# Optimization experiments

Hardware: AMD Instinct MI355X
Metric: run time of the kernel (lower is better)

## Reference

```python
import math
import jax, jax.numpy as jnp
from jax import lax

D_MODEL = 2048
BATCH = 1
SEQ = 16384
DEPTH = 1
DEC_BATCH = 16
DEC_SEQ = 16
PAST_LEN = 1024

CHUNK = 64
Q_BLOCK = 128
N_HEADS_A = 16
HEAD_DIM_A = 128
IDX_HEADS = 16
IDX_DIM = 64
TOPK_MAX = 256
REL_BUCKETS = 32
REL_MAX_DIST = 128
N_HEADS_B = 16
QK_NOPE_DIM = 128
ROPE_DIM = 64
V_DIM_B = 128
Q_LORA = 512
KV_LORA = 256
ROPE_THETA = 10000.0
MLA_SCALE = (QK_NOPE_DIM + ROPE_DIM) ** -0.5
A_SCALE = HEAD_DIM_A ** -0.5
D_FF = 4 * D_MODEL
EPS = 1e-6
NEG_INF = -1e30
COL_SIZES = (N_HEADS_A * HEAD_DIM_A, N_HEADS_A * HEAD_DIM_A, N_HEADS_A * HEAD_DIM_A,
             IDX_HEADS * IDX_DIM, IDX_DIM, IDX_HEADS,
             Q_LORA, KV_LORA, ROPE_DIM,
             D_MODEL, D_MODEL)
IN_COLS = sum(COL_SIZES)


def rmsnorm(x, g):
    xf = x.astype(jnp.float32)
    y = xf * lax.rsqrt(jnp.mean(xf * xf, axis=-1, keepdims=True) + EPS)
    return (y * g.astype(jnp.float32)).astype(x.dtype)


def split_cols(z):
    outs, off = [], 0
    for n in COL_SIZES:
        outs.append(z[..., off:off + n])
        off += n
    return outs


def rope(x, pos):
    half = ROPE_DIM // 2
    inv_freq = jnp.power(ROPE_THETA, -jnp.arange(half, dtype=jnp.float32) / half)
    ang = pos.astype(jnp.float32)[:, None] * inv_freq[None, :]
    shp = (ang.shape[0],) + (1,) * (x.ndim - 3) + (half,)
    cos = jnp.cos(ang).reshape(shp)
    sin = jnp.sin(ang).reshape(shp)
    x1 = x[..., :half].astype(jnp.float32)
    x2 = x[..., half:].astype(jnp.float32)
    return jnp.concatenate([x1 * cos - x2 * sin, x1 * sin + x2 * cos], axis=-1).astype(x.dtype)


def t5_bucket(rel):
    nb = REL_BUCKETS // 2
    ret = (rel > 0).astype(jnp.int32) * nb
    n = jnp.abs(rel)
    max_exact = nb // 2
    large = max_exact + (jnp.log(jnp.maximum(n, 1).astype(jnp.float32) / max_exact)
                         / math.log(REL_MAX_DIST / max_exact) * (nb - max_exact)).astype(jnp.int32)
    large = jnp.minimum(large, nb - 1)
    return ret + jnp.where(n < max_exact, n, large)


def dsa_attend(q, ix_q, ix_w, qpos, k_all, v_all, ixk_all, kpos, rel_table, topk):
    dots = jnp.einsum('bthd,bsd->bths', ix_q, ixk_all)
    score = jnp.einsum('bths,bth->bts', jax.nn.relu(dots), ix_w).astype(jnp.float32)
    admissible = (kpos[None, :] // CHUNK) <= (qpos[:, None] // CHUNK)
    score = jnp.where(admissible[None], score, NEG_INF)
    top_val, top_idx = lax.top_k(score, topk)
    valid = top_val > 0.5 * NEG_INF
    take = jax.vmap(lambda rows, idx: rows[idx])
    k_sel = take(k_all, top_idx)
    v_sel = take(v_all, top_idx)
    logits = jnp.einsum('bthd,btkhd->bhtk', q, k_sel).astype(jnp.float32) * A_SCALE
    rel = kpos[top_idx] - qpos[None, :, None]
    bias = jnp.moveaxis(rel_table[t5_bucket(rel)], -1, 1).astype(jnp.float32)
    logits = jnp.where(valid[:, None], logits + bias, NEG_INF)
    p = jax.nn.softmax(logits, axis=-1).astype(v_sel.dtype)
    out = jnp.einsum('bhtk,btkhd->bthd', p, v_sel)
    return out.reshape(out.shape[0], out.shape[1], -1)


def mla_attend(q_nope, q_rope, qpos, k_nope, k_rope, v, kpos):
    logits = (jnp.einsum('bthd,bshd->bhts', q_nope, k_nope)
              + jnp.einsum('bthr,bsr->bhts', q_rope, k_rope)).astype(jnp.float32) * MLA_SCALE
    visible = (kpos[None, :] // CHUNK) <= (qpos[:, None] // CHUNK)
    logits = jnp.where(visible[None, None], logits, NEG_INF)
    p = jax.nn.softmax(logits, axis=-1).astype(v.dtype)
    out = jnp.einsum('bhts,bshd->bthd', p, v)
    return out.reshape(out.shape[0], out.shape[1], -1)


def to_blocks(a):
    b, l = a.shape[0], a.shape[1]
    return a.reshape((b, l // Q_BLOCK, Q_BLOCK) + a.shape[2:]).swapaxes(0, 1)


def from_blocks(a):
    nb, b, q = a.shape[0], a.shape[1], a.shape[2]
    return a.swapaxes(0, 1).reshape((b, nb * q) + a.shape[3:])


def trunk_layer(x, past, rel_table, norm_mix_g, w_in, q_lora_g, w_uq, kv_lora_g, w_uk, w_uv,
                w_out, norm_ffn_g, w_ff_up, w_ff_down, topk, blocked):
    b, l, _ = x.shape
    p_len = 0 if past is None else past[0].shape[1]
    qpos = p_len + jnp.arange(l, dtype=jnp.int32)
    kpos = jnp.arange(p_len + l, dtype=jnp.int32)

    h = rmsnorm(x, norm_mix_g)
    z = h @ w_in
    a_q, a_k, a_v, ix_q, ix_k, ix_w, cq, ckv, kr, gate_a, gate_b = split_cols(z)
    a_q = a_q.reshape(b, l, N_HEADS_A, HEAD_DIM_A)
    a_k = a_k.reshape(b, l, N_HEADS_A, HEAD_DIM_A)
    a_v = a_v.reshape(b, l, N_HEADS_A, HEAD_DIM_A)
    ix_q = ix_q.reshape(b, l, IDX_HEADS, IDX_DIM)
    ix_w = ix_w * (IDX_HEADS ** -0.5)

    c_q = rmsnorm(cq, q_lora_g)
    qb = jnp.einsum('blc,chd->blhd', c_q, w_uq)
    qb_nope = qb[..., :QK_NOPE_DIM]
    qb_rope = rope(qb[..., QK_NOPE_DIM:], qpos)
    c_kv = rmsnorm(ckv, kv_lora_g)
    k_rope_new = rope(kr, qpos)

    new_state = (a_k, a_v, ix_k, c_kv, k_rope_new)
    if past is None:
        keys = new_state
    else:
        keys = tuple(jnp.concatenate([pr, nw.astype(pr.dtype)], axis=1) for pr, nw in zip(past, new_state))
    k_all, v_all, ixk_all, ckv_all, kr_all = keys
    kb_nope = jnp.einsum('bsc,chd->bshd', ckv_all, w_uk)
    vb = jnp.einsum('bsc,chd->bshd', ckv_all, w_uv)

    if blocked:
        def block_fn(args):
            aq, iq, iw, qp, bqn, bqr = args
            return (dsa_attend(aq, iq, iw, qp, k_all, v_all, ixk_all, kpos, rel_table, topk),
                    mla_attend(bqn, bqr, qp, kb_nope, kr_all, vb, kpos))
        xs = (to_blocks(a_q), to_blocks(ix_q), to_blocks(ix_w), qpos.reshape(-1, Q_BLOCK),
              to_blocks(qb_nope), to_blocks(qb_rope))
        oa_blk, ob_blk = lax.map(block_fn, xs)
        o_a = from_blocks(oa_blk)
        o_b = from_blocks(ob_blk)
    else:
        o_a = dsa_attend(a_q, ix_q, ix_w, qpos, k_all, v_all, ixk_all, kpos, rel_table, topk)
        o_b = mla_attend(qb_nope, qb_rope, qpos, kb_nope, kr_all, vb, kpos)

    mix = jax.nn.sigmoid(gate_a) * o_a + jax.nn.sigmoid(gate_b) * o_b
    x = x + mix @ w_out
    h2 = rmsnorm(x, norm_ffn_g)
    x = x + jnp.square(jax.nn.relu(h2 @ w_ff_up)) @ w_ff_down
    return x, new_state


def setup_inputs(seed: int = 0) -> dict:
    key = jax.random.key(seed)
    ks = jax.random.split(key, 24)
    f32 = jnp.float32
    nrm = lambda k, shp, s=1.0: jax.random.normal(k, shp, f32) * s
    return {
        "x_prompt": nrm(ks[0], (BATCH, SEQ, D_MODEL)),
        "x_sample": nrm(ks[1], (DEC_BATCH, DEC_SEQ, D_MODEL)),
        "cache_a_k": nrm(ks[2], (DEPTH, DEC_BATCH, PAST_LEN, N_HEADS_A, HEAD_DIM_A)),
        "cache_a_v": nrm(ks[3], (DEPTH, DEC_BATCH, PAST_LEN, N_HEADS_A, HEAD_DIM_A)),
        "cache_a_idx_k": nrm(ks[4], (DEPTH, DEC_BATCH, PAST_LEN, IDX_DIM)),
        "cache_b_ckv": nrm(ks[5], (DEPTH, DEC_BATCH, PAST_LEN, KV_LORA)),
        "cache_b_krope": nrm(ks[6], (DEPTH, DEC_BATCH, PAST_LEN, ROPE_DIM)),
        "rel_bias_table": nrm(ks[7], (REL_BUCKETS, N_HEADS_A), 0.5),
        "norm_mix_g": 1.0 + nrm(ks[8], (DEPTH, D_MODEL), 0.05),
        "w_in": nrm(ks[9], (DEPTH, D_MODEL, IN_COLS), D_MODEL ** -0.5),
        "q_lora_g": 1.0 + nrm(ks[10], (DEPTH, Q_LORA), 0.05),
        "w_uq": nrm(ks[11], (DEPTH, Q_LORA, N_HEADS_B, QK_NOPE_DIM + ROPE_DIM), Q_LORA ** -0.5),
        "kv_lora_g": 1.0 + nrm(ks[12], (DEPTH, KV_LORA), 0.05),
        "w_uk": nrm(ks[13], (DEPTH, KV_LORA, N_HEADS_B, QK_NOPE_DIM), KV_LORA ** -0.5),
        "w_uv": nrm(ks[14], (DEPTH, KV_LORA, N_HEADS_B, V_DIM_B), KV_LORA ** -0.5),
        "w_out": nrm(ks[15], (DEPTH, D_MODEL, D_MODEL), D_MODEL ** -0.5),
        "norm_ffn_g": 1.0 + nrm(ks[16], (DEPTH, D_MODEL), 0.05),
        "w_ff_up": nrm(ks[17], (DEPTH, D_MODEL, D_FF), D_MODEL ** -0.5),
        "w_ff_down": nrm(ks[18], (DEPTH, D_FF, D_MODEL), D_FF ** -0.5),
        "final_norm_g": 1.0 + nrm(ks[19], (D_MODEL,), 0.05),
    }


def reference(x_prompt, x_sample, cache_a_k, cache_a_v, cache_a_idx_k, cache_b_ckv, cache_b_krope,
              rel_bias_table, norm_mix_g, w_in, q_lora_g, w_uq, kv_lora_g, w_uk, w_uv, w_out,
              norm_ffn_g, w_ff_up, w_ff_down, final_norm_g):
    topk_p = min(TOPK_MAX, x_prompt.shape[1] // 4)
    topk_s = min(TOPK_MAX, (cache_a_k.shape[2] + x_sample.shape[1]) // 4)
    hp, hs = x_prompt, x_sample
    st_p, st_s = [], []
    for l in range(DEPTH):
        params = (norm_mix_g[l], w_in[l], q_lora_g[l], w_uq[l], kv_lora_g[l], w_uk[l], w_uv[l],
                  w_out[l], norm_ffn_g[l], w_ff_up[l], w_ff_down[l])
        hp, sp = trunk_layer(hp, None, rel_bias_table, *params, topk=topk_p, blocked=True)
        past = (cache_a_k[l], cache_a_v[l], cache_a_idx_k[l], cache_b_ckv[l], cache_b_krope[l])
        hs, ss = trunk_layer(hs, past, rel_bias_table, *params, topk=topk_s, blocked=False)
        st_p.append(sp)
        st_s.append(ss)
    y_prompt = rmsnorm(hp, final_norm_g)
    y_sample = rmsnorm(hs, final_norm_g)
    a_k_p = jnp.stack([s[0] for s in st_p])
    a_v_p = jnp.stack([s[1] for s in st_p])
    a_idx_p = jnp.stack([s[2] for s in st_p])
    b_ckv_p = jnp.stack([s[3] for s in st_p])
    b_kr_p = jnp.stack([s[4] for s in st_p])
    a_k_s = jnp.stack([s[0] for s in st_s])
    a_v_s = jnp.stack([s[1] for s in st_s])
    a_idx_s = jnp.stack([s[2] for s in st_s])
    b_ckv_s = jnp.stack([s[3] for s in st_s])
    b_kr_s = jnp.stack([s[4] for s in st_s])
    return (y_prompt, y_sample, a_k_p, a_v_p, a_idx_p, b_ckv_p, b_kr_p, a_k_s, a_v_s, a_idx_s, b_ckv_s, b_kr_s)
```

## Files before the change

kernel.hip:

```cpp
#include <hip/hip_runtime.h>
#include <hip/hip_cooperative_groups.h>
#include <cstdio>
#include <cstdint>
namespace cg = cooperative_groups;

typedef unsigned short u16;
typedef __attribute__((ext_vector_type(8))) short bf16x8;
typedef __attribute__((ext_vector_type(4))) short bf16x4;
typedef __attribute__((ext_vector_type(4))) float f32x4;
typedef __attribute__((ext_vector_type(2))) float f32x2;
typedef __attribute__((ext_vector_type(2))) __bf16 bf16x2_t;
typedef __attribute__((ext_vector_type(4))) unsigned u32x4;
typedef __attribute__((ext_vector_type(2))) unsigned u32x2;

#define DI __device__ __forceinline__

constexpr int MP = 16384;
constexpr int MS = 256;
constexpr int MT = MP + MS;
constexpr int DM = 2048;
constexpr int INC = 12176;
constexpr int INP = 12288;
constexpr int SK = 1040;
constexpr int KROWS = MP + 16 * SK;
constexpr int VSS = 1088;
constexpr int DFF = 8192;
constexpr int ZRW = 832;
#ifndef PH
#define PH 0x7ff
#endif
#ifndef REP
#define REP 0
#endif
#define NREP(k) (((REP >> (k)) & 1) + 1)
constexpr int NTHREADS = 256;
constexpr int LDS_BYTES = 75776;

constexpr size_t O_Y = 0;
constexpr size_t O_AKP = 34078720;
constexpr size_t O_AVP = 67633152;
constexpr size_t O_IDXP = 101187584;
constexpr size_t O_CKVP = 102236160;
constexpr size_t O_KRP = 106430464;
constexpr size_t O_AKS = 107479040;
constexpr size_t O_AVS = 108003328;
constexpr size_t O_IDXS = 108527616;
constexpr size_t O_CKVS = 108544000;
constexpr size_t O_KRS = 108609536;

struct Params {
  const float *x_p, *x_s, *c_ak, *c_av, *c_idx, *c_ckv, *c_kr, *rel, *g_mix, *w_in, *g_q, *w_uq, *g_kv, *w_uk, *w_uv, *w_out, *g_ffn, *w_up, *w_down, *g_fin;
// ... 21 lines not shown
  return __builtin_amdgcn_fdot2_f32_bf16(__builtin_bit_cast(bf16x2_t, a), __builtin_bit_cast(bf16x2_t, b), c, false);
}
DI float wave_sum(float v) {
#pragma unroll
  for (int o = 32; o > 0; o >>= 1) v += __shfl_xor(v, o);
  return v;
}
DI int qpos_of(int t) { return t < MP ? t : 1024 + ((t - MP) & 15); }
DI int krow_of(int t) { return t < MP ? t : MP + ((t - MP) >> 4) * SK + 1024 + ((t - MP) & 15); }
DI float inv_freq(int i) { return exp2f(-(float)i * 0.41524101186092029f); }

DI void transpose_tile(const float* __restrict__ W, int K, int N, u16* __restrict__ Wt, int tile, float* s  ) {
  const int nkt = K >> 6;
  const int kt = tile % nkt, nt = tile / nkt;
  const int k0 = kt << 6, n0 = nt << 6;
  const int tid = otid();
  const int c = tid & 63, r0 = tid >> 6;
  __syncthreads();
#pragma unroll
  for (int i = 0; i < 16; ++i) {
    int r = i * 4 + r0;
    float v = (n0 + c < N) ? W[(size_t)(k0 + r) * N + n0 + c] : 0.f;
    s[r * 65 + c] = v;
  }
  __syncthreads();
  const int kp = (tid & 31) * 2, rr0 = tid >> 5;
#pragma unroll
  for (int i = 0; i < 8; ++i) {
    int rr = i * 8 + rr0;
    unsigned pk = cvtpk(s[kp * 65 + rr], s[(kp + 1) * 65 + rr]);
    *(unsigned*)(Wt + (size_t)(n0 + rr) * K + k0 + kp) = pk;
// ... 11 lines not shown
  ss = wave_sum(ss);
  float r = rsqrtf(ss * (1.f / 2048.f) + 1e-6f);
#pragma unroll
  for (int i = 0; i < 8; ++i) {
    f32x4 gg = *(const f32x4*)(g + i * 256 + lane * 4);
    u32x2 o;
    o[0] = cvtpk(v[i][0] * r * gg[0], v[i][1] * r * gg[1]);
    o[1] = cvtpk(v[i][2] * r * gg[2], v[i][3] * r * gg[3]);
    *(u32x2*)(out + i * 256 + lane * 4) = o;
  }
}

enum { EPI_IN = 0, EPI_QB, EPI_BF16, EPI_VT, EPI_RES, EPI_RELU2, EPI_ACC };
constexpr float QSC = 0.07216878364870322f * 1.4426950408889634f;
constexpr int LSTR = 72;

template <int EPI>
DI void gemm_epilogue(const Params& p, f32x4 (&acc)[8][4], int m0, int n0, int wr, int wc, int fr, int fq, u16* Cb, int ldc) {
  const int cw = n0 + wc * 64;
#pragma clang loop unroll(full)
  for (int m = 0; m < 8; ++m) {
    const int rb = m0 + wr * 128 + m * 16 + fq * 4;
    if (EPI == EPI_QB) {
      const int within = cw % 192;
      if (within == 128) {
#pragma clang loop unroll(full)
        for (int n = 0; n < 2; ++n) {
          const int i = n * 16 + fr;
#pragma clang loop unroll(full)
          for (int j = 0; j < 4; ++j) {
// ... 58 lines not shown
          Cb[(size_t)row * ldc + col] = f2bf(v);
        } else if (EPI == EPI_RES) {
          float xv = row < MP ? p.x_p[(size_t)row * 2048 + col] : p.x_s[(size_t)(row - MP) * 2048 + col];
          p.out[O_Y + (size_t)row * 2048 + col] = xv + v;
        } else if (EPI == EPI_RELU2) {
          float r = fmaxf(v, 0.f);
          p.U[(size_t)row * DFF + col] = f2bf(r * r);
        } else if (EPI == EPI_ACC) {
          p.out[O_Y + (size_t)row * 2048 + col] += v;
        }
      }
    }
  }
}

template <int EPI>
DI void gemm_tile(const Params& p, const u16* __restrict__ A, int lda, const u16* __restrict__ Bt, int ldb, int K, int m0, int n0,
                  char* smem, u16* Cb, int ldc) {
  u16* sA = (u16*)smem;
  u16* sB = sA + 256 * LSTR;
  const int tid = otid(), lane = tid & 63, w = tid >> 6;
  const int wr = w >> 1, wc = w & 1, fr = lane & 15, fq = lane >> 4;
  f32x4 acc[8][4];
#pragma unroll
  for (int m = 0; m < 8; ++m)
#pragma unroll
    for (int n = 0; n < 4; ++n) acc[m][n] = (f32x4){0.f, 0.f, 0.f, 0.f};
  const int lr = tid >> 3, lk = (tid & 7) * 8;
  const u16* Ag = A + (size_t)(m0 + lr) * lda + lk;
  const u16* Bg = Bt + (size_t)(n0 + lr) * ldb + lk;
  const int nk = K >> 6;
  const u16* cA = sA + (wr * 128 + fr) * LSTR + fq * 8;
  const u16* cB = sB + (wc * 64 + fr) * LSTR + fq * 8;
  for (int kt = 0; kt < nk; ++kt) {
    const int k0 = kt << 6;
    __syncthreads();
    {
      u32x4 ra[8], rb[4];
#pragma unroll
      for (int i = 0; i < 8; ++i) ra[i] = *(const u32x4*)(Ag + (size_t)(i * 32) * lda + k0);
#pragma unroll
      for (int i = 0; i < 4; ++i) rb[i] = *(const u32x4*)(Bg + (size_t)(i * 32) * ldb + k0);
#pragma unroll
      for (int i = 0; i < 8; ++i) *(u32x4*)(sA + (lr + i * 32) * LSTR + lk) = ra[i];
#pragma unroll
      for (int i = 0; i < 4; ++i) *(u32x4*)(sB + (lr + i * 32) * LSTR + lk) = rb[i];
    }
    __syncthreads();
#pragma unroll
    for (int ks = 0; ks < 2; ++ks) {
      bf16x8 bfr[4];
#pragma unroll
      for (int n = 0; n < 4; ++n) bfr[n] = *(const bf16x8*)(cB + n * 16 * LSTR + ks * 32);
#pragma unroll
      for (int mh = 0; mh < 2; ++mh) {
        bf16x8 af[4];
#pragma unroll
        for (int m = 0; m < 4; ++m) af[m] = *(const bf16x8*)(cA + (mh * 4 + m) * 16 * LSTR + ks * 32);
#pragma unroll
        for (int m = 0; m < 4; ++m)
#pragma unroll
          for (int n = 0; n < 4; ++n)
            acc[mh * 4 + m][n] = __builtin_amdgcn_mfma_f32_16x16x32_bf16(af[m], bfr[n], acc[mh * 4 + m][n], 0, 0, 0);
      }
    }
  }
  gemm_epilogue<EPI>(p, acc, m0, n0, wr, wc, fr, fq, Cb, ldc);
}

template <int EPI>
DI void gemm_phase(const Params& p, const u16* A, int lda, const u16* Bt, int ldb, int K, int mtiles, int ntiles, char* smem, u16* Cb, int ldc,
                   int start, int stride) {
  const int total = mtiles * ntiles;
  const int GM = 8;
  for (int id = start; id < total; id += stride) {
    const int per = GM * ntiles;
    const int g = id / per, rem = id - g * per;
    const int fm = g * GM;
    const int gsz = min(GM, mtiles - fm);
    const int mt = fm + rem % gsz, nt = rem / gsz;
    gemm_tile<EPI>(p, A, lda, Bt, ldb, K, mt * 256, nt * 128, smem, Cb, ldc);
  }
}

DI void post_row(const Params& p, int t, int lane) {
  const float* zr = p.out + O_Y + (size_t)t * ZRW;
  {
    f32x4 a = *(const f32x4*)(zr + lane * 4), b = *(const f32x4*)(zr + 256 + lane * 4);
    float ss = a[0] * a[0] + a[1] * a[1] + a[2] * a[2] + a[3] * a[3] + b[0] * b[0] + b[1] * b[1] + b[2] * b[2] + b[3] * b[3];
    ss = wave_sum(ss);
    float r = rsqrtf(ss * (1.f / 512.f) + 1e-6f);
    f32x4 ga = *(const f32x4*)(p.g_q + lane * 4), gb = *(const f32x4*)(p.g_q + 256 + lane * 4);
    u32x2 o;
    o[0] = cvtpk(a[0] * r * ga[0], a[1] * r * ga[1]); o[1] = cvtpk(a[2] * r * ga[2], a[3] * r * ga[3]);
    *(u32x2*)(p.CQ + (size_t)t * 512 + lane * 4) = o;
    o[0] = cvtpk(b[0] * r * gb[0], b[1] * r * gb[1]); o[1] = cvtpk(b[2] * r * gb[2], b[3] * r * gb[3]);
// ... 35 lines not shown
DI void radix_select(unsigned* sc, int* hist, int* misc, int n, unsigned long long* sel, int tid, int lane, int w) {
  __syncthreads();
  unsigned prefix = 0;
  int remaining = 256;
#pragma unroll 1
  for (int pass = 0; pass < 3; ++pass) {
    const int shift = pass == 0 ? 21 : (pass == 1 ? 10 : 0);
    const int bits = pass == 2 ? 10 : 11;
    const unsigned bmask = (1u << bits) - 1u;
    if (pass > 0) {
      *(int4*)&hist[tid * 8] = make_int4(0, 0, 0, 0);
      *(int4*)&hist[tid * 8 + 4] = make_int4(0, 0, 0, 0);
      __syncthreads();
      const int hs = shift + bits;
      const unsigned want = prefix >> hs;
      for (int i = tid * 4; i < n; i += NTHREADS * 4) {
        const u32x4 u4 = *(const u32x4*)(sc + i);
#pragma unroll
        for (int e = 0; e < 4; ++e)
          if ((u4[e] >> hs) == want) atomicAdd(&hist[(u4[e] >> shift) & bmask], 1);
      }
      __syncthreads();
    }
    const int4 h0 = *(const int4*)&hist[tid * 8], h1 = *(const int4*)&hist[tid * 8 + 4];
    const int s8 = h0.x + h0.y + h0.z + h0.w + h1.x + h1.y + h1.z + h1.w;
    int suf = s8;
#pragma unroll
    for (int d = 1; d < 64; d <<= 1) { int v = __shfl_down(suf, d); if (lane + d < 64) suf += v; }
    if (lane == 0) misc[w] = suf;
    __syncthreads();
    int above = 0;
// ... 29 lines not shown
    bool in = i < n; unsigned u = in ? sc[i] : 0u;
    bool g = in && u > T, e = in && u == T;
    unsigned long long be = __ballot(e);
    int pe = oe + __popcll(be & lt);
    unsigned long long sm = __ballot(g || (e && pe < remaining));
    if (lane == 0 && i0 < n) sel[i0 >> 6] = sm;
    oe += __popcll(be);
  }
}

constexpr int NQ = 4;
DI void topk_group(const Params& p, int t, char* smem, unsigned* scr1, unsigned* scr2, unsigned* scr3) {
  unsigned* sc = (unsigned*)smem;
  int* hist = (int*)(smem + 65536);
  int* misc = hist + 2048;
  const int tid = otid(), lane = tid & 63, w = tid >> 6, fr = lane & 15, fq = lane >> 4;
  int n; const u16* ixk;
  if (t < MP) { n = 64 * ((t >> 6) + 1); ixk = p.IXK; }
  else { int b = (t - MP) >> 4; n = SK; ixk = p.IXK + (size_t)(MP + b * SK) * 64; }
  unsigned long long* sel = p.SEL + (size_t)t * 256;
  __syncthreads();
  if (n <= 256) {
    if (tid < 4) {
      unsigned long long v = (tid < (n >> 6)) ? ~0ull : 0ull;
#pragma unroll
      for (int qi = 0; qi < NQ; ++qi) sel[qi * 256 + tid] = v;
    }
    return;
  }
  *(int4*)&hist[tid * 8] = make_int4(0, 0, 0, 0);
  *(int4*)&hist[tid * 8 + 4] = make_int4(0, 0, 0, 0);
// ... 44 lines not shown
            else if (qi == 2) scr2[kt * 16 + fr] = u;
            else scr3[kt * 16 + fr] = u;
          }
        }
      }
    }
  }
  radix_select(sc, hist, misc, n, sel, tid, lane, w);
#pragma unroll 1
  for (int qi = 1; qi < NQ; ++qi) {
    const unsigned* scr = qi == 1 ? scr1 : (qi == 2 ? scr2 : scr3);
    __syncthreads();
    *(int4*)&hist[tid * 8] = make_int4(0, 0, 0, 0);
    *(int4*)&hist[tid * 8 + 4] = make_int4(0, 0, 0, 0);
    __syncthreads();
    for (int i = tid * 4; i < n; i += NTHREADS * 4) {
      const u32x4 u4 = *(const u32x4*)(scr + i);
      *(u32x4*)(sc + i) = u4;
#pragma unroll
      for (int e = 0; e < 4; ++e) atomicAdd(&hist[u4[e] >> 21], 1);
    }
    radix_select(sc, hist, misc, n, sel + qi * 256, tid, lane, w);
  }
}

constexpr int KSTR = 200;
constexpr int VSTR = 72;

template <int MODE>
DI void attn_item(const Params& p, int item, char* smem, u16* gdst) {
  constexpr int NKS = MODE == 0 ? 6 : 4;
  u16* sK = (u16*)smem;
  u16* sV = sK + 64 * KSTR;
  float* sBias = (float*)(sV + 128 * VSTR);
  const int tid = otid(), lane = tid & 63, w = tid >> 6, fr = lane & 15, fq = lane >> 4;
  int h, q0, nq, krow0, nkeys, ntiles, myt, b = 0, qpos0;
  const u16* vt; size_t vstride;
  const bool sample = item >= 2048;
  if (!sample) {
    const int i = 127 - (item >> 4);
    h = item & 15; q0 = i * 128; nq = 128; krow0 = 0; nkeys = q0 + 128; ntiles = 2 * i + 2; qpos0 = q0;
    vt = (MODE == 0 ? p.VBT_P : p.VAT) + (size_t)h * 128 * MP; vstride = MP;
    myt = (w < 2) ? ntiles - 1 : ntiles;
  } else {
    const int j = item - 2048; b = j >> 4;
    h = j & 15; q0 = MP + b * 16; nq = 16; krow0 = MP + b * SK; nkeys = SK; ntiles = 17; qpos0 = 1024;
    vt = p.VBT_S + ((size_t)b * 2048 + h * 128) * VSS; vstride = VSS;
    myt = ntiles;
  }
  const int wq0 = w * 32;
  const bool active = wq0 < nq;
  if (MODE == 1) {
    __syncthreads();
    for (int i = tid; i < 257; i += NTHREADS) {
      int rel = i - 128;
      int ret = rel > 0 ? 16 : 0;
      int n = rel < 0 ? -rel : rel;
      float lf = logf((float)max(n, 1) / 8.0f) / 2.772588722239781f * 8.0f;
      int large = min(8 + (int)lf, 15);
      int bk = ret + (n < 8 ? n : large);
      sBias[i] = (p.rel[bk * 16 + h] - p.rel[15 * 16 + h]) * 1.4426950408889634f;
    }
  }
  bf16x8 qf[2][NKS];
  int qrow[2];
#pragma unroll
  for (int qt = 0; qt < 2; ++qt) {
    const int qr = min(wq0 + qt * 16 + fr, nq - 1);
// ... 3 lines not shown
    for (int ks = 0; ks < NKS; ++ks) qf[qt][ks] = *(const bf16x8*)(qp + ks * 32);
  }
  f32x4 o[2][8];
#pragma unroll
  for (int qt = 0; qt < 2; ++qt)
#pragma unroll
    for (int dt = 0; dt < 8; ++dt) o[qt][dt] = (f32x4){0.f, 0.f, 0.f, 0.f};
  float mrow[2] = {-1e30f, -1e30f}, lrow[2] = {0.f, 0.f};
  const float SC = (MODE == 0 ? 0.07216878364870322f : 0.08838834764831845f) * 1.4426950408889634f;

  unsigned long long mqn[2] = {0ull, 0ull};
  if (MODE == 1) {
#pragma unroll
    for (int qt = 0; qt < 2; ++qt) mqn[qt] = p.SEL[(size_t)(q0 + qrow[qt]) * 256];
  }
  constexpr int NKL = MODE == 0 ? 6 : 4;
  const bool direct = (MODE == 1) && sample;
  u32x4 rk[NKL], rv[4];
#define KV_LOAD(JT) { const size_t kr0_ = (size_t)(krow0 + (JT) * 64); const u16* kb_ = (MODE == 0 ? p.KB : p.KA) + (kr0_ + (tid >> 4)) * 2048 + h * 128 + (tid & 15) * 8; \
    _Pragma("unroll") for (int i = 0; i < 4; ++i) rk[i] = *(const u32x4*)(kb_ + (size_t)i * 16 * 2048); \
    if (MODE == 0) { const u16* kr_ = p.KR + (kr0_ + (tid >> 3)) * 64 + (tid & 7) * 8; \
      _Pragma("unroll") for (int i = 0; i < 2; ++i) rk[4 + i] = *(const u32x4*)(kr_ + (size_t)i * 32 * 64); } \
    const u16* vp_ = vt + (size_t)(tid >> 3) * vstride + (JT) * 64 + (tid & 7) * 8; \
    _Pragma("unroll") for (int i = 0; i < 4; ++i) rv[i] = *(const u32x4*)(vp_ + (size_t)i * 32 * vstride); }
  if (!direct) KV_LOAD(0)
  for (int jt = 0; jt < ntiles; ++jt) {
    const int key0 = jt * 64;
    unsigned long long mq[2] = {mqn[0], mqn[1]};
    if (MODE == 1) {
      const int jn = min(jt + 1, ntiles - 1);
#pragma unroll
      for (int qt = 0; qt < 2; ++qt) mqn[qt] = p.SEL[(size_t)(q0 + qrow[qt]) * 256 + jn];
    }
    __syncthreads();
    if (!direct) {
      u16* dk = sK + (tid >> 4) * KSTR + (tid & 15) * 8;
#pragma unroll
      for (int i = 0; i < 4; ++i) *(u32x4*)(dk + i * 16 * KSTR) = rk[i];
      if (MODE == 0) {
        u16* dr = sK + (tid >> 3) * KSTR + 128 + (tid & 7) * 8;
#pragma unroll
        for (int i = 0; i < 2; ++i) *(u32x4*)(dr + i * 32 * KSTR) = rk[4 + i];
      }
      u16* dv = sV + (tid >> 3) * VSTR + (tid & 7) * 8;
#pragma unroll
      for (int i = 0; i < 4; ++i) *(u32x4*)(dv + i * 32 * VSTR) = rv[i];
    } else {
#pragma unroll 2
      for (int i = 0; i < 8; ++i) {
        const int c = tid + i * 256;
        const int key = c >> 5, part = c & 31;
        const int s = key0 + key;
        const int sc_ = min(s, SK - 1);
        const size_t o1 = sc_ < 1024 ? ((size_t)b * 1024 + sc_) * 2048 : ((size_t)b * 16 + (sc_ - 1024)) * 2048;
        const float* kp = (sc_ < 1024 ? p.c_ak : p.out + O_AKS) + o1 + h * 128 + part * 4;
        const float* vp = (sc_ < 1024 ? p.c_av : p.out + O_AVS) + o1 + h * 128 + part * 4;
        f32x4 kv = *(const f32x4*)kp, vv = *(const f32x4*)vp;
        u32x2 kk; kk[0] = cvtpk(kv[0], kv[1]); kk[1] = cvtpk(kv[2], kv[3]);
        *(u32x2*)(sK + key * KSTR + part * 4) = kk;
        const bool ok = s < SK;
#pragma unroll
        for (int e = 0; e < 4; ++e) sV[(part * 4 + e) * VSTR + key] = ok ? f2bf(vv[e]) : (u16)0;
      }
    }
    __syncthreads();
    if (!direct) KV_LOAD(min(jt + 1, ntiles - 1))
    if (active && jt < myt) {
      f32x4 s[2][4];
#pragma unroll
      for (int qt = 0; qt < 2; ++qt)
#pragma unroll
        for (int kt = 0; kt < 4; ++kt) s[qt][kt] = (f32x4){0.f, 0.f, 0.f, 0.f};
#pragma unroll
      for (int kt = 0; kt < 4; ++kt) {
#pragma unroll
        for (int ks = 0; ks < NKS; ++ks) {
          bf16x8 kf = *(const bf16x8*)(sK + (kt * 16 + fr) * KSTR + ks * 32 + fq * 8);
          s[0][kt] = __builtin_amdgcn_mfma_f32_16x16x32_bf16(kf, qf[0][ks], s[0][kt], 0, 0, 0);
          s[1][kt] = __builtin_amdgcn_mfma_f32_16x16x32_bf16(kf, qf[1][ks], s[1][kt], 0, 0, 0);
        }
      }
// ... 100 lines not shown
            u32x2 gb = *(const u32x2*)(p.GB + off);
            r[0] = cvtpk(bflo(gb[0]) * o[qt][dt][0] * inv + bflo(ga[0]), bfhi(gb[0]) * o[qt][dt][1] * inv + bfhi(ga[0]));
            r[1] = cvtpk(bflo(gb[1]) * o[qt][dt][2] * inv + bflo(ga[1]), bfhi(gb[1]) * o[qt][dt][3] * inv + bfhi(ga[1]));
          } else {
            r[0] = cvtpk(bflo(ga[0]) * o[qt][dt][0] * inv, bfhi(ga[0]) * o[qt][dt][1] * inv);
            r[1] = cvtpk(bflo(ga[1]) * o[qt][dt][2] * inv, bfhi(ga[1]) * o[qt][dt][3] * inv);
          }
          *(u32x2*)(gdst + off) = r;
        }
      }
    }
  }
}

#undef KV_LOAD
__global__ void __launch_bounds__(NTHREADS, 2) fwd_megakernel(Params p) {
  extern __shared__ __attribute__((aligned(16))) char smem[];
  cg::grid_group grid = cg::this_grid();
#define IDS const int tid = otid(); const int lane = tid & 63, w = tid >> 6; const int bid = blockIdx.x, nb = gridDim.x; \
  const int gw = bid * 4 + w, ngw = nb * 4; (void)tid; (void)lane; (void)gw; (void)ngw; (void)bid; (void)nb;

#if PH & (1 << 0)
  { IDS
  {
    float* st = (float*)smem;
    for (int t = bid; t < 32 * 192; t += nb) transpose_tile(p.w_in, 2048, INC, p.WT_IN, t, st);
    for (int t = bid; t < 8 * 48; t += nb) transpose_tile(p.w_uq, 512, 3072, p.WT_UQ, t, st);
    for (int t = bid; t < 4 * 32; t += nb) transpose_tile(p.w_uk, 256, 2048, p.WT_UK, t, st);
    for (int t = bid; t < 4 * 32; t += nb) transpose_tile(p.w_uv, 256, 2048, p.WT_UV, t, st);
    for (int t = bid; t < 32 * 32; t += nb) transpose_tile(p.w_out, 2048, 2048, p.WT_OUT, t, st);
    for (int t = bid; t < 32 * 128; t += nb) transpose_tile(p.w_up, 2048, 8192, p.WT_UP, t, st);
    for (int t = bid; t < 128 * 32; t += nb) transpose_tile(p.w_down, 8192, 2048, p.WT_DOWN, t, st);
    for (int r = gw; r < MT; r += ngw) {
      const float* x = r < MP ? p.x_p + (size_t)r * 2048 : p.x_s + (size_t)(r - MP) * 2048;
      rms_row_2048(x, p.g_mix, p.H + (size_t)r * 2048, lane);
    }
    const int gt = bid * NTHREADS + tid, ngt = nb * NTHREADS;
    for (int i = gt; i < 16 * 1024 * 64 / 4; i += ngt) {
      int e = i * 4; int b = e >> 16; int rem = e & 65535; int s = rem >> 6, c = rem & 63;
      size_t dst = (size_t)(MP + b * SK + s) * 64 + c;
      f32x4 a = *(const f32x4*)(p.c_idx + e), k = *(const f32x4*)(p.c_kr + e);
      u32x2 o; o[0] = cvtpk(a[0], a[1]); o[1] = cvtpk(a[2], a[3]);
      *(u32x2*)(p.IXK + dst) = o;
      o[0] = cvtpk(k[0], k[1]); o[1] = cvtpk(k[2], k[3]);
      *(u32x2*)(p.KR + dst) = o;
    }
    for (int i = gt; i < 16 * 1024 * 256 / 4; i += ngt) {
      int e = i * 4; int b = e >> 18; int rem = e & 262143; int s = rem >> 8, c = rem & 255;
      size_t dst = (size_t)(MP + b * SK + s) * 256 + c;
      f32x4 a = *(const f32x4*)(p.c_ckv + e);
      u32x2 o; o[0] = cvtpk(a[0], a[1]); o[1] = cvtpk(a[2], a[3]);
      *(u32x2*)(p.CKV + dst) = o;
    }
  }
  }
#endif
  grid.sync();
#if PH & (1 << 1)
  { IDS
  for (int rep = 0; rep < NREP(1); ++rep) gemm_phase<EPI_IN>(p, p.H, 2048, p.WT_IN, 2048, 2048, MT / 256, INP / 128, smem, nullptr, 0, bid, nb);
  }
#endif
  grid.sync();
#if PH & (1 << 2)
  { IDS
  for (int t = gw; t < MT; t += ngw) post_row(p, t, lane);
  for (int rep = 0; rep < NREP(2); ++rep) for (int t = bid * NQ; t < MT; t += nb * NQ)
    topk_group(p, t, smem, (unsigned*)(p.out + O_Y + 14000000) + (size_t)bid * 16384, (unsigned*)(p.out + O_Y + 14000000) + (size_t)(512 + bid) * 16384,
               (unsigned*)p.H + (size_t)bid * 16384);
  }
#endif
  grid.sync();
#if PH & (1 << 3)
  { IDS
    const int total = 2048 + 256;
    for (int rep = 0; rep < NREP(3); ++rep) {
      u16* gdst = (rep + 1 < NREP(3)) ? (u16*)(p.out + O_Y) : p.GA;
      for (int r = 0;; ++r) {
        int id = (r & 1) ? r * nb + (nb - 1 - bid) : r * nb + bid;
        if (r * nb >= total) break;
        if (id < total) attn_item<1>(p, id, smem, gdst);
      }
    }
  }
#endif
  grid.sync();
#if PH & (1 << 4)
  { IDS
  {
    const int gt = bid * NTHREADS + tid, ngt = nb * NTHREADS;
    for (int i = gt; i < 16 * 2048 * 6; i += ngt) {
      int r = i / 6, c = i - r * 6;
      *(u32x4*)(p.VBT_S + (size_t)r * VSS + SK + c * 8) = (u32x4){0u, 0u, 0u, 0u};
    }
    const int nqb = (MT / 256) * 24, nkb = (KROWS / 256) * 16;
    const int total = nqb + 2 * nkb;
    for (int id = bid; id < total; id += nb) {
      if (id < nqb) gemm_phase<EPI_QB>(p, p.CQ, 512, p.WT_UQ, 512, 512, MT / 256, 24, smem, p.QB, 3072, id, 1 << 30);
      else if (id < nqb + nkb) gemm_phase<EPI_BF16>(p, p.CKV, 256, p.WT_UK, 256, 256, KROWS / 256, 16, smem, p.KB, 2048, id - nqb, 1 << 30);
      else gemm_phase<EPI_VT>(p, p.CKV, 256, p.WT_UV, 256, 256, KROWS / 256, 16, smem, nullptr, 0, id - nqb - nkb, 1 << 30);
    }
  }
  }
#endif
  grid.sync();
#if PH & (1 << 5)
  { IDS
  {
    const int total = 2048 + 256;
    for (int rep = 0; rep < NREP(5); ++rep) {
      u16* gdst = (rep + 1 < NREP(5)) ? (u16*)(p.out + O_Y) : p.GB;
      for (int r = 0;; ++r) {
        int id = (r & 1) ? r * nb + (nb - 1 - bid) : r * nb + bid;
        if (r * nb >= total) break;
        if (id < total) attn_item<0>(p, id, smem, gdst);
      }
    }
  }
  }
#endif
  grid.sync();
#if PH & (1 << 6)
  { IDS
  gemm_phase<EPI_RES>(p, p.GB, 2048, p.WT_OUT, 2048, 2048, MT / 256, 16, smem, nullptr, 0, bid, nb);
  }
#endif
  grid.sync();
#if PH & (1 << 7)
  { IDS
  for (int r = gw; r < MT; r += ngw) rms_row_2048(p.out + O_Y + (size_t)r * 2048, p.g_ffn, p.H2 + (size_t)r * 2048, lane);
  }
#endif
  grid.sync();
#if PH & (1 << 8)
  { IDS
  gemm_phase<EPI_RELU2>(p, p.H2, 2048, p.WT_UP, 2048, 2048, MT / 256, 64, smem, nullptr, 0, bid, nb);
  }
#endif
  grid.sync();
#if PH & (1 << 9)
  { IDS
  gemm_phase<EPI_ACC>(p, p.U, DFF, p.WT_DOWN, DFF, DFF, MT / 256, 16, smem, nullptr, 0, bid, nb);
  }
#endif
  grid.sync();
#if PH & (1 << 10)
  { IDS
  for (int r = gw; r < MT; r += ngw) {
    float* x = p.out + O_Y + (size_t)r * 2048;
    f32x4 v[8];
    float ss = 0.f;
#pragma unroll
    for (int i = 0; i < 8; ++i) {
      v[i] = *(const f32x4*)(x + i * 256 + lane * 4);
      ss += v[i][0] * v[i][0] + v[i][1] * v[i][1] + v[i][2] * v[i][2] + v[i][3] * v[i][3];
    }
    ss = wave_sum(ss);
// ... 8 lines not shown
  }
#endif
}

extern "C" void kernel_launch(void* const* d_in, const int* in_sizes, int n_in, void* d_out, int out_size, void* d_ws, size_t ws_size,
                              hipStream_t stream) {
  static int grid_blocks = 0;
  if (!grid_blocks) {
    int dev = 0, cus = 0, per_cu = 0;
    hipGetDevice(&dev);
    hipDeviceGetAttribute(&cus, hipDeviceAttributeMultiprocessorCount, dev);
    if (hipFuncSetAttribute((const void*)fwd_megakernel, hipFuncAttributeMaxDynamicSharedMemorySize, LDS_BYTES) != hipSuccess)
      fprintf(stderr, "kernel_launch: hipFuncSetAttribute failed\n");
    hipOccupancyMaxActiveBlocksPerMultiprocessor(&per_cu, (const void*)fwd_megakernel, NTHREADS, LDS_BYTES);
    if (per_cu < 1) per_cu = 1;
    if (per_cu > 2) per_cu = 2;
    grid_blocks = cus * per_cu;
  }
  Params p{};
  const float* const* in = (const float* const*)d_in;
  p.x_p = in[0]; p.x_s = in[1]; p.c_ak = in[2]; p.c_av = in[3]; p.c_idx = in[4]; p.c_ckv = in[5]; p.c_kr = in[6]; p.rel = in[7];
  p.g_mix = in[8]; p.w_in = in[9]; p.g_q = in[10]; p.w_uq = in[11]; p.g_kv = in[12]; p.w_uk = in[13]; p.w_uv = in[14]; p.w_out = in[15];
  p.g_ffn = in[16]; p.w_up = in[17]; p.w_down = in[18]; p.g_fin = in[19];
  p.out = (float*)d_out;
  char* ws = (char*)d_ws;
  size_t off = 0;
  auto alloc = [&](size_t bytes) { char* r = ws + off; off += (bytes + 255) & ~(size_t)255; return r; };
  p.WT_UQ = (u16*)alloc((size_t)3072 * 512 * 2);
  p.WT_UK = (u16*)alloc((size_t)2048 * 256 * 2);
  p.WT_UV = (u16*)alloc((size_t)2048 * 256 * 2);
  p.WT_OUT = (u16*)alloc((size_t)2048 * 2048 * 2);
// ... 38 lines not shown
```

Before: 9.581 ms.

## Use 512-thread blocks with 256x256 GEMM tiles and double-buffered LDS staging

```diff
diff --git a/kernel.hip b/kernel.hip
--- a/kernel.hip
+++ b/kernel.hip
@@ -33,8 +33,9 @@
 #define REP 0
 #endif
 #define NREP(k) (((REP >> (k)) & 1) + 1)
-constexpr int NTHREADS = 256;
-constexpr int LDS_BYTES = 75776;
+constexpr int NTHREADS = 512;
+constexpr int VB_LDS = 75776;
+constexpr int LDS_BYTES = 2 * VB_LDS;
 
 constexpr size_t O_Y = 0;
 constexpr size_t O_AKP = 34078720;
@@ -86,7 +87,7 @@
   const int nkt = K >> 6;
   const int kt = tile % nkt, nt = tile / nkt;
   const int k0 = kt << 6, n0 = nt << 6;
-  const int tid = otid();
+  const int tid = otid() & 255;
   const int c = tid & 63, r0 = tid >> 6;
   __syncthreads();
 #pragma unroll
@@ -128,6 +129,9 @@
 enum { EPI_IN = 0, EPI_QB, EPI_BF16, EPI_VT, EPI_RES, EPI_RELU2, EPI_ACC };
 constexpr float QSC = 0.07216878364870322f * 1.4426950408889634f;
 constexpr int LSTR = 72;
+#ifndef PFA
+#define PFA 8
+#endif
 
 template <int EPI>
 DI void gemm_epilogue(const Params& p, f32x4 (&acc)[8][4], int m0, int n0, int wr, int wc, int fr, int fq, u16* Cb, int ldc) {
@@ -216,13 +220,13 @@
   }
 }
 
+constexpr int GSTAGE = 512 * LSTR;
 template <int EPI>
 DI void gemm_tile(const Params& p, const u16* __restrict__ A, int lda, const u16* __restrict__ Bt, int ldb, int K, int m0, int n0,
                   char* smem, u16* Cb, int ldc) {
-  u16* sA = (u16*)smem;
-  u16* sB = sA + 256 * LSTR;
+  u16* sbase = (u16*)smem;
   const int tid = otid(), lane = tid & 63, w = tid >> 6;
-  const int wr = w >> 1, wc = w & 1, fr = lane & 15, fq = lane >> 4;
+  const int wr = w >> 2, wc = w & 3, fr = lane & 15, fq = lane >> 4;
   f32x4 acc[8][4];
 #pragma unroll
   for (int m = 0; m < 8; ++m)
@@ -232,23 +236,21 @@
   const u16* Ag = A + (size_t)(m0 + lr) * lda + lk;
   const u16* Bg = Bt + (size_t)(n0 + lr) * ldb + lk;
   const int nk = K >> 6;
-  const u16* cA = sA + (wr * 128 + fr) * LSTR + fq * 8;
-  const u16* cB = sB + (wc * 64 + fr) * LSTR + fq * 8;
+  u32x4 ra[4], rb[4];
+#define G_LOAD(T) { const int k_ = (T) << 6; _Pragma("unroll") for (int i = 0; i < 4; ++i) { \
+    ra[i] = *(const u32x4*)(Ag + (size_t)(i * 64) * lda + k_); rb[i] = *(const u32x4*)(Bg + (size_t)(i * 64) * ldb + k_); } }
+#define L_STORE(ST) { u16* dA_ = sbase + (ST) * GSTAGE + lr * LSTR + lk; u16* dB_ = dA_ + 256 * LSTR; _Pragma("unroll") for (int i = 0; i < 4; ++i) { \
+    *(u32x4*)(dA_ + i * 64 * LSTR) = ra[i]; *(u32x4*)(dB_ + i * 64 * LSTR) = rb[i]; } }
+  G_LOAD(0)
+  L_STORE(0)
+  G_LOAD(1)
+#pragma unroll 1
   for (int kt = 0; kt < nk; ++kt) {
-    const int k0 = kt << 6;
     __syncthreads();
-    {
-      u32x4 ra[8], rb[4];
-#pragma unroll
-      for (int i = 0; i < 8; ++i) ra[i] = *(const u32x4*)(Ag + (size_t)(i * 32) * lda + k0);
-#pragma unroll
-      for (int i = 0; i < 4; ++i) rb[i] = *(const u32x4*)(Bg + (size_t)(i * 32) * ldb + k0);
-#pragma unroll
-      for (int i = 0; i < 8; ++i) *(u32x4*)(sA + (lr + i * 32) * LSTR + lk) = ra[i];
-#pragma unroll
-      for (int i = 0; i < 4; ++i) *(u32x4*)(sB + (lr + i * 32) * LSTR + lk) = rb[i];
-    }
-    __syncthreads();
+    if (kt + 1 < nk) L_STORE((kt + 1) & 1)
+    G_LOAD(min(kt + 2, nk - 1))
+    const u16* cA = sbase + (kt & 1) * GSTAGE + (wr * 128 + fr) * LSTR + fq * 8;
+    const u16* cB = sbase + (kt & 1) * GSTAGE + 256 * LSTR + (wc * 64 + fr) * LSTR + fq * 8;
 #pragma unroll
     for (int ks = 0; ks < 2; ++ks) {
       bf16x8 bfr[4];
@@ -267,6 +269,8 @@
       }
     }
   }
+#undef G_LOAD
+#undef L_STORE
   gemm_epilogue<EPI>(p, acc, m0, n0, wr, wc, fr, fq, Cb, ldc);
 }
 
@@ -281,7 +285,7 @@
     const int fm = g * GM;
     const int gsz = min(GM, mtiles - fm);
     const int mt = fm + rem % gsz, nt = rem / gsz;
-    gemm_tile<EPI>(p, A, lda, Bt, ldb, K, mt * 256, nt * 128, smem, Cb, ldc);
+    gemm_tile<EPI>(p, A, lda, Bt, ldb, K, mt * 256, nt * 256, smem, Cb, ldc);
   }
 }
 
@@ -347,7 +351,7 @@
       __syncthreads();
       const int hs = shift + bits;
       const unsigned want = prefix >> hs;
-      for (int i = tid * 4; i < n; i += NTHREADS * 4) {
+      for (int i = tid * 4; i < n; i += 256 * 4) {
         const u32x4 u4 = *(const u32x4*)(sc + i);
 #pragma unroll
         for (int e = 0; e < 4; ++e)
@@ -407,7 +411,7 @@
   unsigned* sc = (unsigned*)smem;
   int* hist = (int*)(smem + 65536);
   int* misc = hist + 2048;
-  const int tid = otid(), lane = tid & 63, w = tid >> 6, fr = lane & 15, fq = lane >> 4;
+  const int tid = otid() & 255, lane = tid & 63, w = tid >> 6, fr = lane & 15, fq = lane >> 4;
   int n; const u16* ixk;
   if (t < MP) { n = 64 * ((t >> 6) + 1); ixk = p.IXK; }
   else { int b = (t - MP) >> 4; n = SK; ixk = p.IXK + (size_t)(MP + b * SK) * 64; }
@@ -482,7 +486,7 @@
     *(int4*)&hist[tid * 8] = make_int4(0, 0, 0, 0);
     *(int4*)&hist[tid * 8 + 4] = make_int4(0, 0, 0, 0);
     __syncthreads();
-    for (int i = tid * 4; i < n; i += NTHREADS * 4) {
+    for (int i = tid * 4; i < n; i += 256 * 4) {
       const u32x4 u4 = *(const u32x4*)(scr + i);
       *(u32x4*)(sc + i) = u4;
 #pragma unroll
@@ -498,28 +502,28 @@
 template <int MODE>
 DI void attn_item(const Params& p, int item, char* smem, u16* gdst) {
   constexpr int NKS = MODE == 0 ? 6 : 4;
-  u16* sK = (u16*)smem;
-  u16* sV = sK + 64 * KSTR;
-  float* sBias = (float*)(sV + 128 * VSTR);
+  constexpr int ASTAGE = 64 * KSTR + 128 * VSTR;
+  u16* sbase = (u16*)smem;
+  float* sBias = (float*)(sbase + 2 * ASTAGE);
   const int tid = otid(), lane = tid & 63, w = tid >> 6, fr = lane & 15, fq = lane >> 4;
   int h, q0, nq, krow0, nkeys, ntiles, myt, b = 0, qpos0;
   const u16* vt; size_t vstride;
-  const bool sample = item >= 2048;
+  const bool sample = item >= 1024;
   if (!sample) {
-    const int i = 127 - (item >> 4);
-    h = item & 15; q0 = i * 128; nq = 128; krow0 = 0; nkeys = q0 + 128; ntiles = 2 * i + 2; qpos0 = q0;
+    const int i = 63 - (item >> 4);
+    h = item & 15; q0 = i * 256; nq = 256; krow0 = 0; nkeys = q0 + 256; ntiles = 4 * i + 4; qpos0 = q0;
     vt = (MODE == 0 ? p.VBT_P : p.VAT) + (size_t)h * 128 * MP; vstride = MP;
-    myt = (w < 2) ? ntiles - 1 : ntiles;
+    myt = ntiles - 3 + (w >> 1);
   } else {
-    const int j = item - 2048; b = j >> 4;
+    const int j = item - 1024; b = j >> 4;
     h = j & 15; q0 = MP + b * 16; nq = 16; krow0 = MP + b * SK; nkeys = SK; ntiles = 17; qpos0 = 1024;
     vt = p.VBT_S + ((size_t)b * 2048 + h * 128) * VSS; vstride = VSS;
     myt = ntiles;
   }
   const int wq0 = w * 32;
   const bool active = wq0 < nq;
+  __syncthreads();
   if (MODE == 1) {
-    __syncthreads();
     for (int i = tid; i < 257; i += NTHREADS) {
       int rel = i - 128;
       int ret = rel > 0 ? 16 : 0;
@@ -553,18 +557,28 @@
 #pragma unroll
     for (int qt = 0; qt < 2; ++qt) mqn[qt] = p.SEL[(size_t)(q0 + qrow[qt]) * 256];
   }
-  constexpr int NKL = MODE == 0 ? 6 : 4;
+  constexpr int NKL = MODE == 0 ? 3 : 2;
   const bool direct = (MODE == 1) && sample;
-  u32x4 rk[NKL], rv[4];
+  u32x4 rk[NKL], rv[2];
 #define KV_LOAD(JT) { const size_t kr0_ = (size_t)(krow0 + (JT) * 64); const u16* kb_ = (MODE == 0 ? p.KB : p.KA) + (kr0_ + (tid >> 4)) * 2048 + h * 128 + (tid & 15) * 8; \
-    _Pragma("unroll") for (int i = 0; i < 4; ++i) rk[i] = *(const u32x4*)(kb_ + (size_t)i * 16 * 2048); \
-    if (MODE == 0) { const u16* kr_ = p.KR + (kr0_ + (tid >> 3)) * 64 + (tid & 7) * 8; \
-      _Pragma("unroll") for (int i = 0; i < 2; ++i) rk[4 + i] = *(const u32x4*)(kr_ + (size_t)i * 32 * 64); } \
+    _Pragma("unroll") for (int i = 0; i < 2; ++i) rk[i] = *(const u32x4*)(kb_ + (size_t)i * 32 * 2048); \
+    if (MODE == 0) rk[NKL - 1] = *(const u32x4*)(p.KR + (kr0_ + (tid >> 3)) * 64 + (tid & 7) * 8); \
     const u16* vp_ = vt + (size_t)(tid >> 3) * vstride + (JT) * 64 + (tid & 7) * 8; \
-    _Pragma("unroll") for (int i = 0; i < 4; ++i) rv[i] = *(const u32x4*)(vp_ + (size_t)i * 32 * vstride); }
-  if (!direct) KV_LOAD(0)
+    _Pragma("unroll") for (int i = 0; i < 2; ++i) rv[i] = *(const u32x4*)(vp_ + (size_t)i * 64 * vstride); }
+#define KV_STORE(ST) { u16* sk_ = sbase + (ST) * ASTAGE; u16* dk_ = sk_ + (tid >> 4) * KSTR + (tid & 15) * 8; \
+    _Pragma("unroll") for (int i = 0; i < 2; ++i) *(u32x4*)(dk_ + i * 32 * KSTR) = rk[i]; \
+    if (MODE == 0) *(u32x4*)(sk_ + (tid >> 3) * KSTR + 128 + (tid & 7) * 8) = rk[NKL - 1]; \
+    u16* dv_ = sk_ + 64 * KSTR + (tid >> 3) * VSTR + (tid & 7) * 8; \
+    _Pragma("unroll") for (int i = 0; i < 2; ++i) *(u32x4*)(dv_ + i * 64 * VSTR) = rv[i]; }
+  if (!direct) {
+    KV_LOAD(0)
+    KV_STORE(0)
+    KV_LOAD(min(1, ntiles - 1))
+  }
   for (int jt = 0; jt < ntiles; ++jt) {
     const int key0 = jt * 64;
+    u16* sK = sbase + (jt & 1) * ASTAGE;
+    u16* sV = sK + 64 * KSTR;
     unsigned long long mq[2] = {mqn[0], mqn[1]};
     if (MODE == 1) {
       const int jn = min(jt + 1, ntiles - 1);
@@ -573,21 +587,12 @@
     }
     __syncthreads();
     if (!direct) {
-      u16* dk = sK + (tid >> 4) * KSTR + (tid & 15) * 8;
-#pragma unroll
-      for (int i = 0; i < 4; ++i) *(u32x4*)(dk + i * 16 * KSTR) = rk[i];
-      if (MODE == 0) {
-        u16* dr = sK + (tid >> 3) * KSTR + 128 + (tid & 7) * 8;
-#pragma unroll
-        for (int i = 0; i < 2; ++i) *(u32x4*)(dr + i * 32 * KSTR) = rk[4 + i];
-      }
-      u16* dv = sV + (tid >> 3) * VSTR + (tid & 7) * 8;
-#pragma unroll
-      for (int i = 0; i < 4; ++i) *(u32x4*)(dv + i * 32 * VSTR) = rv[i];
+      if (jt + 1 < ntiles) KV_STORE((jt + 1) & 1)
+      KV_LOAD(min(jt + 2, ntiles - 1))
     } else {
 #pragma unroll 2
-      for (int i = 0; i < 8; ++i) {
-        const int c = tid + i * 256;
+      for (int i = 0; i < 4; ++i) {
+        const int c = tid + i * NTHREADS;
         const int key = c >> 5, part = c & 31;
         const int s = key0 + key;
         const int sc_ = min(s, SK - 1);
@@ -601,9 +606,8 @@
 #pragma unroll
         for (int e = 0; e < 4; ++e) sV[(part * 4 + e) * VSTR + key] = ok ? f2bf(vv[e]) : (u16)0;
       }
-    }
-    __syncthreads();
-    if (!direct) KV_LOAD(min(jt + 1, ntiles - 1))
+      __syncthreads();
+    }
     if (active && jt < myt) {
       f32x4 s[2][4];
 #pragma unroll
@@ -734,23 +738,26 @@
 }
 
 #undef KV_LOAD
-__global__ void __launch_bounds__(NTHREADS, 2) fwd_megakernel(Params p) {
+#undef KV_STORE
+__global__ void __launch_bounds__(NTHREADS) fwd_megakernel(Params p) {
   extern __shared__ __attribute__((aligned(16))) char smem[];
   cg::grid_group grid = cg::this_grid();
 #define IDS const int tid = otid(); const int lane = tid & 63, w = tid >> 6; const int bid = blockIdx.x, nb = gridDim.x; \
-  const int gw = bid * 4 + w, ngw = nb * 4; (void)tid; (void)lane; (void)gw; (void)ngw; (void)bid; (void)nb;
+  const int gw = bid * 8 + w, ngw = nb * 8; (void)tid; (void)lane; (void)gw; (void)ngw; (void)bid; (void)nb;
 
 #if PH & (1 << 0)
   { IDS
   {
-    float* st = (float*)smem;
-    for (int t = bid; t < 32 * 192; t += nb) transpose_tile(p.w_in, 2048, INC, p.WT_IN, t, st);
-    for (int t = bid; t < 8 * 48; t += nb) transpose_tile(p.w_uq, 512, 3072, p.WT_UQ, t, st);
-    for (int t = bid; t < 4 * 32; t += nb) transpose_tile(p.w_uk, 256, 2048, p.WT_UK, t, st);
-    for (int t = bid; t < 4 * 32; t += nb) transpose_tile(p.w_uv, 256, 2048, p.WT_UV, t, st);
-    for (int t = bid; t < 32 * 32; t += nb) transpose_tile(p.w_out, 2048, 2048, p.WT_OUT, t, st);
-    for (int t = bid; t < 32 * 128; t += nb) transpose_tile(p.w_up, 2048, 8192, p.WT_UP, t, st);
-    for (int t = bid; t < 128 * 32; t += nb) transpose_tile(p.w_down, 8192, 2048, p.WT_DOWN, t, st);
+    const int vb = tid >> 8;
+    float* st = (float*)(smem + vb * VB_LDS);
+    const int vbid = bid * 2 + vb, nvb = nb * 2;
+    for (int t = vbid; t < 32 * 192; t += nvb) transpose_tile(p.w_in, 2048, INC, p.WT_IN, t, st);
+    for (int t = vbid; t < 8 * 48; t += nvb) transpose_tile(p.w_uq, 512, 3072, p.WT_UQ, t, st);
+    for (int t = vbid; t < 4 * 32; t += nvb) transpose_tile(p.w_uk, 256, 2048, p.WT_UK, t, st);
+    for (int t = vbid; t < 4 * 32; t += nvb) transpose_tile(p.w_uv, 256, 2048, p.WT_UV, t, st);
+    for (int t = vbid; t < 32 * 32; t += nvb) transpose_tile(p.w_out, 2048, 2048, p.WT_OUT, t, st);
+    for (int t = vbid; t < 32 * 128; t += nvb) transpose_tile(p.w_up, 2048, 8192, p.WT_UP, t, st);
+    for (int t = vbid; t < 128 * 32; t += nvb) transpose_tile(p.w_down, 8192, 2048, p.WT_DOWN, t, st);
     for (int r = gw; r < MT; r += ngw) {
       const float* x = r < MP ? p.x_p + (size_t)r * 2048 : p.x_s + (size_t)(r - MP) * 2048;
       rms_row_2048(x, p.g_mix, p.H + (size_t)r * 2048, lane);
@@ -778,22 +785,26 @@
   grid.sync();
 #if PH & (1 << 1)
   { IDS
-  for (int rep = 0; rep < NREP(1); ++rep) gemm_phase<EPI_IN>(p, p.H, 2048, p.WT_IN, 2048, 2048, MT / 256, INP / 128, smem, nullptr, 0, bid, nb);
+  for (int rep = 0; rep < NREP(1); ++rep) gemm_phase<EPI_IN>(p, p.H, 2048, p.WT_IN, 2048, 2048, MT / 256, INP / 256, smem, nullptr, 0, bid, nb);
   }
 #endif
   grid.sync();
 #if PH & (1 << 2)
   { IDS
   for (int t = gw; t < MT; t += ngw) post_row(p, t, lane);
-  for (int rep = 0; rep < NREP(2); ++rep) for (int t = bid * NQ; t < MT; t += nb * NQ)
-    topk_group(p, t, smem, (unsigned*)(p.out + O_Y + 14000000) + (size_t)bid * 16384, (unsigned*)(p.out + O_Y + 14000000) + (size_t)(512 + bid) * 16384,
-               (unsigned*)p.H + (size_t)bid * 16384);
+  {
+    const int vb = tid >> 8, vbid = bid * 2 + vb;
+    char* sm = smem + vb * VB_LDS;
+    for (int rep = 0; rep < NREP(2); ++rep) for (int t = vbid * NQ; t < MT; t += nb * 2 * NQ)
+      topk_group(p, t, sm, (unsigned*)(p.out + O_Y + 14000000) + (size_t)vbid * 16384, (unsigned*)(p.out + O_Y + 14000000) + (size_t)(512 + vbid) * 16384,
+                 (unsigned*)p.H + (size_t)vbid * 16384);
+  }
   }
 #endif
   grid.sync();
 #if PH & (1 << 3)
   { IDS
-    const int total = 2048 + 256;
+    const int total = 1024 + 256;
     for (int rep = 0; rep < NREP(3); ++rep) {
       u16* gdst = (rep + 1 < NREP(3)) ? (u16*)(p.out + O_Y) : p.GA;
       for (int r = 0;; ++r) {
@@ -813,12 +824,12 @@
       int r = i / 6, c = i - r * 6;
       *(u32x4*)(p.VBT_S + (size_t)r * VSS + SK + c * 8) = (u32x4){0u, 0u, 0u, 0u};
     }
-    const int nqb = (MT / 256) * 24, nkb = (KROWS / 256) * 16;
+    const int nqb = (MT / 256) * 12, nkb = (KROWS / 256) * 8;
     const int total = nqb + 2 * nkb;
     for (int id = bid; id < total; id += nb) {
-      if (id < nqb) gemm_phase<EPI_QB>(p, p.CQ, 512, p.WT_UQ, 512, 512, MT / 256, 24, smem, p.QB, 3072, id, 1 << 30);
-      else if (id < nqb + nkb) gemm_phase<EPI_BF16>(p, p.CKV, 256, p.WT_UK, 256, 256, KROWS / 256, 16, smem, p.KB, 2048, id - nqb, 1 << 30);
-      else gemm_phase<EPI_VT>(p, p.CKV, 256, p.WT_UV, 256, 256, KROWS / 256, 16, smem, nullptr, 0, id - nqb - nkb, 1 << 30);
+      if (id < nqb) gemm_phase<EPI_QB>(p, p.CQ, 512, p.WT_UQ, 512, 512, MT / 256, 12, smem, p.QB, 3072, id, 1 << 30);
+      else if (id < nqb + nkb) gemm_phase<EPI_BF16>(p, p.CKV, 256, p.WT_UK, 256, 256, KROWS / 256, 8, smem, p.KB, 2048, id - nqb, 1 << 30);
+      else gemm_phase<EPI_VT>(p, p.CKV, 256, p.WT_UV, 256, 256, KROWS / 256, 8, smem, nullptr, 0, id - nqb - nkb, 1 << 30);
     }
   }
   }
@@ -827,7 +838,7 @@
 #if PH & (1 << 5)
   { IDS
   {
-    const int total = 2048 + 256;
+    const int total = 1024 + 256;
     for (int rep = 0; rep < NREP(5); ++rep) {
       u16* gdst = (rep + 1 < NREP(5)) ? (u16*)(p.out + O_Y) : p.GB;
       for (int r = 0;; ++r) {
@@ -842,7 +853,7 @@
   grid.sync();
 #if PH & (1 << 6)
   { IDS
-  gemm_phase<EPI_RES>(p, p.GB, 2048, p.WT_OUT, 2048, 2048, MT / 256, 16, smem, nullptr, 0, bid, nb);
+  gemm_phase<EPI_RES>(p, p.GB, 2048, p.WT_OUT, 2048, 2048, MT / 256, 8, smem, nullptr, 0, bid, nb);
   }
 #endif
   grid.sync();
@@ -854,13 +865,13 @@
   grid.sync();
 #if PH & (1 << 8)
   { IDS
-  gemm_phase<EPI_RELU2>(p, p.H2, 2048, p.WT_UP, 2048, 2048, MT / 256, 64, smem, nullptr, 0, bid, nb);
+  gemm_phase<EPI_RELU2>(p, p.H2, 2048, p.WT_UP, 2048, 2048, MT / 256, 32, smem, nullptr, 0, bid, nb);
   }
 #endif
   grid.sync();
 #if PH & (1 << 9)
   { IDS
-  gemm_phase<EPI_ACC>(p, p.U, DFF, p.WT_DOWN, DFF, DFF, MT / 256, 16, smem, nullptr, 0, bid, nb);
+  gemm_phase<EPI_ACC>(p, p.U, DFF, p.WT_DOWN, DFF, DFF, MT / 256, 8, smem, nullptr, 0, bid, nb);
   }
 #endif
   grid.sync();
@@ -899,7 +910,7 @@
       fprintf(stderr, "kernel_launch: hipFuncSetAttribute failed\n");
     hipOccupancyMaxActiveBlocksPerMultiprocessor(&per_cu, (const void*)fwd_megakernel, NTHREADS, LDS_BYTES);
     if (per_cu < 1) per_cu = 1;
-    if (per_cu > 2) per_cu = 2;
+    if (per_cu > 1) per_cu = 1;
     grid_blocks = cus * per_cu;
   }
   Params p{};
```

After: 9.452 ms. About the same (-1.4%).
